# Performance work log

Measured on AMD Instinct MI355X. Metric: run time of the kernel, lower is better.

The kernel has to match this reference:

```python
import jax, jax.numpy as jnp
from jax import lax
import numpy as np

D_MODEL = 2048
BATCH = 1
SEQ = 16384
DEPTH = 2

D_FF = 5632
NORM_EPS = 1e-6
NEG = -1e30

A_HEADS = 4
A_DQK = 128
A_DV = 256
A_WIDTH = A_HEADS * A_DV
A_CHUNK = 64

B_HEADS = 8
B_Q_LORA = 384
B_KV_LORA = 256
B_NOPE = 128
B_ROPE = 64
B_DV = 128
B_QBLOCK = 128
ROPE_BASE = 10000.0

C_WIDTH = 1024
C_BLOCKS = 8
C_BLOCK_DIM = C_WIDTH // C_BLOCKS
C_CONV = 4
C_POW = 8.0

N_BRANCH = 3
BR_WIDTH = 1024

IN_SPLITS = (A_HEADS * A_DQK, A_HEADS * A_DQK, A_WIDTH, A_HEADS, A_HEADS, A_WIDTH,
             B_Q_LORA, B_KV_LORA, B_ROPE,
             C_WIDTH,
             N_BRANCH * D_MODEL)
N_IN = sum(IN_SPLITS)


def rmsnorm(x, g):
    xf = x.astype(jnp.float32)
    y = xf * lax.rsqrt(jnp.mean(xf * xf, axis=-1, keepdims=True) + NORM_EPS)
    return (y * g.astype(jnp.float32)).astype(x.dtype)


def swiglu(x, w_gate, w_up, w_down):
    return (jax.nn.silu(x @ w_gate) * (x @ w_up)) @ w_down


def apply_rope(x, cos, sin):
    xf = x.astype(jnp.float32)
    x1, x2 = jnp.split(xf, 2, axis=-1)
    return jnp.concatenate([x1 * cos - x2 * sin, x1 * sin + x2 * cos], axis=-1).astype(x.dtype)


def _to_chunks(t):
    b, s, h = t.shape[:3]
    t = t.reshape((b, s // A_CHUNK, A_CHUNK, h) + t.shape[3:])
    perm = (1, 0, 3, 2) + tuple(range(4, t.ndim))
    return t.transpose(perm)


def mlstm_chunkwise(q, k, v, i_pre, f_pre):
    b, s, h, _ = q.shape
    qf = q.astype(jnp.float32) * (A_DQK ** -0.5)
    kf = k.astype(jnp.float32)
    vf = v.astype(jnp.float32)
    log_i = i_pre.astype(jnp.float32)
    log_f = jax.nn.log_sigmoid(f_pre.astype(jnp.float32))
    xs = (_to_chunks(qf), _to_chunks(kf), _to_chunks(vf), _to_chunks(log_i), _to_chunks(log_f))
    causal = jnp.tril(jnp.ones((A_CHUNK, A_CHUNK), dtype=bool))

    def step(carry, inp):
        c_prev, n_prev, m_prev = carry
        qc, kc, vc, ic, lfc = inp
        bcum = jnp.cumsum(lfc, axis=-1)
        b_tot = bcum[..., -1]
        d_intra = bcum[..., :, None] - bcum[..., None, :] + ic[..., None, :]
        d_intra = jnp.where(causal, d_intra, NEG)
        d_inter = bcum + m_prev[..., None]
        m_t = jnp.maximum(jnp.max(d_intra, axis=-1), d_inter)
        w_intra = jnp.exp(d_intra - m_t[..., None])
        w_inter = jnp.exp(d_inter - m_t)
        sc = jnp.einsum('bhtd,bhsd->bhts', qc, kc) * w_intra
        num = (jnp.einsum('bhts,bhsv->bhtv', sc, vc)
               + w_inter[..., None] * jnp.einsum('bhtd,bhdv->bhtv', qc, c_prev))
        den = jnp.sum(sc, axis=-1) + w_inter * jnp.einsum('bhtd,bhd->bht', qc, n_prev)
        h_out = num / jnp.maximum(jnp.abs(den), jnp.exp(-m_t))[..., None]
        d_state = b_tot[..., None] - bcum + ic
        m_new = jnp.maximum(b_tot + m_prev, jnp.max(d_state, axis=-1))
        w_state = jnp.exp(d_state - m_new[..., None])
        w_prev = jnp.exp(b_tot + m_prev - m_new)
        c_new = w_prev[..., None, None] * c_prev + jnp.einsum('bhs,bhsd,bhsv->bhdv', w_state, kc, vc)
        n_new = w_prev[..., None] * n_prev + jnp.einsum('bhs,bhsd->bhd', w_state, kc)
        return (c_new, n_new, m_new), h_out

    init = (jnp.zeros((b, h, A_DQK, A_DV), jnp.float32),
            jnp.zeros((b, h, A_DQK), jnp.float32),
            jnp.full((b, h), NEG, jnp.float32))
    _, hs = lax.scan(step, init, xs)
    return hs.transpose(1, 0, 3, 2, 4).reshape(b, s, h, A_DV)


def mla_attention(q, k, v):
    b, s, h, dk = q.shape
    nb = s // B_QBLOCK
    scale = (B_NOPE + B_ROPE) ** -0.5
    qb = q.reshape(b, nb, B_QBLOCK, h, dk).transpose(1, 0, 2, 3, 4)
    kpos = jnp.arange(s)

    def block(args):
        qblk, start = args
        sc = jnp.einsum('bqhd,bkhd->bhqk', qblk, k).astype(jnp.float32) * scale
        qpos = start + jnp.arange(B_QBLOCK)
        sc = jnp.where(kpos[None, :] <= qpos[:, None], sc, NEG)
        p = jax.nn.softmax(sc, axis=-1)
        return jnp.einsum('bhqk,bkhd->bqhd', p.astype(v.dtype), v)

    out = lax.map(block, (qb, jnp.arange(nb) * B_QBLOCK))
    return out.transpose(1, 0, 2, 3, 4).reshape(b, s, h * B_DV)


def causal_depthwise_conv(x, w, bias):
    y = lax.conv_general_dilated(x, w[:, None, :].astype(x.dtype), window_strides=(1,),
                                 padding=[(C_CONV - 1, 0)],
                                 dimension_numbers=('NWC', 'WIO', 'NWC'),
                                 feature_group_count=x.shape[-1])
    return y + bias


def rg_lru(x, w_a, b_a, w_x, b_x, lam):
    b, s, c = x.shape
    xb = x.reshape(b, s, C_BLOCKS, C_BLOCK_DIM)
    r = jax.nn.sigmoid(jnp.einsum('bsnd,nde->bsne', xb, w_a).reshape(b, s, c) + b_a).astype(jnp.float32)
    gi = jax.nn.sigmoid(jnp.einsum('bsnd,nde->bsne', xb, w_x).reshape(b, s, c) + b_x).astype(jnp.float32)
    log_a = -C_POW * r * jax.nn.softplus(-lam.astype(jnp.float32))
    a = jnp.exp(log_a)
    u = jnp.sqrt(-jnp.expm1(2.0 * log_a)) * (gi * x.astype(jnp.float32))

    def combine(left, right):
        a1, b1 = left
        a2, b2 = right
        return a1 * a2, a2 * b1 + b2

    _, h = lax.associative_scan(combine, (a, u), axis=1)
    return h.astype(x.dtype)


def hybrid_layer(x, cos, sin, ffn1_norm, ffn1_w_gate, ffn1_w_up, ffn1_w_down, mix_norm, w_in,
                 mlstm_gate_bias, mlstm_out_norm, mla_q_norm, mla_w_uq, mla_kv_norm, mla_w_ukv,
                 lru_conv_w, lru_conv_b, lru_w_a, lru_b_a, lru_w_x, lru_b_x, lru_lambda,
                 w_branch, w_out, ffn2_norm, ffn2_w_gate, ffn2_w_up, ffn2_w_down):
    b, s, _ = x.shape
    x = x + 0.5 * swiglu(rmsnorm(x, ffn1_norm), ffn1_w_gate, ffn1_w_up, ffn1_w_down)

    u = rmsnorm(x, mix_norm)
    proj = u @ w_in
    offsets = np.cumsum(IN_SPLITS)[:-1].tolist()
    (a_q, a_k, a_v, a_i, a_f, a_o, b_cq, b_ckv, b_kr, c_x, gates) = jnp.split(proj, offsets, axis=-1)

    h_a = mlstm_chunkwise(a_q.reshape(b, s, A_HEADS, A_DQK), a_k.reshape(b, s, A_HEADS, A_DQK),
                          a_v.reshape(b, s, A_HEADS, A_DV),
                          a_i + mlstm_gate_bias[:A_HEADS], a_f + mlstm_gate_bias[A_HEADS:])
    h_a = rmsnorm(h_a, mlstm_out_norm.reshape(A_HEADS, A_DV)).reshape(b, s, A_WIDTH)
    y_a = (jax.nn.sigmoid(a_o.astype(jnp.float32)) * h_a).astype(x.dtype)

    q = (rmsnorm(b_cq, mla_q_norm) @ mla_w_uq).reshape(b, s, B_HEADS, B_NOPE + B_ROPE)
    q_nope, q_rope = jnp.split(q, [B_NOPE], axis=-1)
    q_rope = apply_rope(q_rope, cos[None, :, None, :], sin[None, :, None, :])
    kv = (rmsnorm(b_ckv, mla_kv_norm) @ mla_w_ukv).reshape(b, s, B_HEADS, B_NOPE + B_DV)
    k_nope, v_b = jnp.split(kv, [B_NOPE], axis=-1)
    k_rope = apply_rope(b_kr, cos[None], sin[None])
    k_b = jnp.concatenate([k_nope, jnp.broadcast_to(k_rope[:, :, None, :], (b, s, B_HEADS, B_ROPE))], axis=-1)
    q_b = jnp.concatenate([q_nope, q_rope], axis=-1)
    y_b = mla_attention(q_b, k_b, v_b)

    xc = causal_depthwise_conv(c_x, lru_conv_w, lru_conv_b)
    y_c = rg_lru(xc, lru_w_a, lru_b_a, lru_w_x, lru_b_x, lru_lambda)

    branches = jnp.stack([y_a, y_b, y_c], axis=2)
    proj_b = jnp.einsum('bsjc,jcd->bsjd', branches, w_branch)
    g = jax.nn.sigmoid(gates.reshape(b, s, N_BRANCH, D_MODEL))
    z = jnp.sum(g * proj_b, axis=2)
    x = x + z @ w_out

    x = x + 0.5 * swiglu(rmsnorm(x, ffn2_norm), ffn2_w_gate, ffn2_w_up, ffn2_w_down)
    return x


def setup_inputs(seed: int = 0) -> dict:
    key = jax.random.key(seed)
    ks = jax.random.split(key, 32)
    f32 = jnp.float32
    L = DEPTH

    def nrm(k, shape, fan_in):
        return jax.random.normal(k, shape, f32) * (fan_in ** -0.5)

    def gain(k, shape):
        return 1.0 + 0.01 * jax.random.normal(k, shape, f32)

    f_bias = jnp.linspace(3.0, 6.0, A_HEADS, dtype=f32)[None, :] + 0.01 * jax.random.normal(ks[7], (L, A_HEADS), f32)
    i_bias = 0.1 * jax.random.normal(ks[8], (L, A_HEADS), f32)
    a8 = jax.random.uniform(ks[20], (L, C_WIDTH), f32, 0.9, 0.999)
    a_base = a8 ** (1.0 / C_POW)
    lam = jnp.log(a_base) - jnp.log1p(-a_base)
    return {
        "x": jax.random.normal(ks[0], (BATCH, SEQ, D_MODEL), f32),
        "ffn1_norm": gain(ks[1], (L, D_MODEL)),
        "ffn1_w_gate": nrm(ks[2], (L, D_MODEL, D_FF), D_MODEL),
        "ffn1_w_up": nrm(ks[3], (L, D_MODEL, D_FF), D_MODEL),
        "ffn1_w_down": nrm(ks[4], (L, D_FF, D_MODEL), D_FF),
        "mix_norm": gain(ks[5], (L, D_MODEL)),
        "w_in": nrm(ks[6], (L, D_MODEL, N_IN), D_MODEL),
        "mlstm_gate_bias": jnp.concatenate([i_bias, f_bias], axis=-1),
        "mlstm_out_norm": gain(ks[9], (L, A_WIDTH)),
        "mla_q_norm": gain(ks[10], (L, B_Q_LORA)),
        "mla_w_uq": nrm(ks[11], (L, B_Q_LORA, B_HEADS * (B_NOPE + B_ROPE)), B_Q_LORA),
        "mla_kv_norm": gain(ks[12], (L, B_KV_LORA)),
        "mla_w_ukv": nrm(ks[13], (L, B_KV_LORA, B_HEADS * (B_NOPE + B_DV)), B_KV_LORA),
        "lru_conv_w": nrm(ks[14], (L, C_CONV, C_WIDTH), C_CONV),
        "lru_conv_b": 0.01 * jax.random.normal(ks[15], (L, C_WIDTH), f32),
        "lru_w_a": nrm(ks[16], (L, C_BLOCKS, C_BLOCK_DIM, C_BLOCK_DIM), C_BLOCK_DIM),
        "lru_b_a": 0.01 * jax.random.normal(ks[17], (L, C_WIDTH), f32),
        "lru_w_x": nrm(ks[18], (L, C_BLOCKS, C_BLOCK_DIM, C_BLOCK_DIM), C_BLOCK_DIM),
        "lru_b_x": 0.01 * jax.random.normal(ks[19], (L, C_WIDTH), f32),
        "lru_lambda": lam,
        "w_branch": nrm(ks[21], (L, N_BRANCH, BR_WIDTH, D_MODEL), BR_WIDTH),
        "w_out": nrm(ks[22], (L, D_MODEL, D_MODEL), D_MODEL),
        "ffn2_norm": gain(ks[23], (L, D_MODEL)),
        "ffn2_w_gate": nrm(ks[24], (L, D_MODEL, D_FF), D_MODEL),
        "ffn2_w_up": nrm(ks[25], (L, D_MODEL, D_FF), D_MODEL),
        "ffn2_w_down": nrm(ks[26], (L, D_FF, D_MODEL), D_FF),
        "final_norm": gain(ks[27], (D_MODEL,)),
    }


def reference(x, ffn1_norm, ffn1_w_gate, ffn1_w_up, ffn1_w_down, mix_norm, w_in,
              mlstm_gate_bias, mlstm_out_norm, mla_q_norm, mla_w_uq, mla_kv_norm, mla_w_ukv,
              lru_conv_w, lru_conv_b, lru_w_a, lru_b_a, lru_w_x, lru_b_x, lru_lambda,
              w_branch, w_out, ffn2_norm, ffn2_w_gate, ffn2_w_up, ffn2_w_down, final_norm):
    s = x.shape[1]
    pos = jnp.arange(s, dtype=jnp.float32)
    inv_freq = jnp.power(ROPE_BASE, -jnp.arange(0, B_ROPE, 2, dtype=jnp.float32) / B_ROPE)
    ang = pos[:, None] * inv_freq[None, :]
    cos, sin = jnp.cos(ang), jnp.sin(ang)
    for l in range(DEPTH):
        x = hybrid_layer(x, cos, sin, ffn1_norm[l], ffn1_w_gate[l], ffn1_w_up[l], ffn1_w_down[l],
                         mix_norm[l], w_in[l], mlstm_gate_bias[l], mlstm_out_norm[l],
                         mla_q_norm[l], mla_w_uq[l], mla_kv_norm[l], mla_w_ukv[l],
                         lru_conv_w[l], lru_conv_b[l], lru_w_a[l], lru_b_a[l], lru_w_x[l], lru_b_x[l],
# ... rest of the reference not shown
```

## Files before the change

### kernel.hip

```cpp
#include <hip/hip_runtime.h>
#include <hip/hip_cooperative_groups.h>
#include <cstdio>
#include <cstdint>
namespace cg = cooperative_groups;

#define DI __device__ __forceinline__
#define LAS __attribute__((address_space(3)))
typedef unsigned short bf16_t;
typedef short bf16x8 __attribute__((ext_vector_type(8)));
typedef short s16x4 __attribute__((ext_vector_type(4)));
typedef float f32x2 __attribute__((ext_vector_type(2)));
typedef float f32x4 __attribute__((ext_vector_type(4)));
typedef float f32x16 __attribute__((ext_vector_type(16)));
typedef unsigned u32x2 __attribute__((ext_vector_type(2)));
typedef unsigned u32x4 __attribute__((ext_vector_type(4)));
typedef __bf16 bf16x2_t __attribute__((ext_vector_type(2)));

constexpr int S = 16384, DM = 2048, FF = 5632, NIN = 10952, NP = 11008;
constexpr float EPS = 1e-6f;
constexpr int PC_Q = 0, PC_K = 512, PC_V = 1024, PC_O = 2048, PC_CQ = 3072, PC_CKV = 3456, PC_KR = 3712, PC_CX = 3776, PC_G = 4800, PC_I = 10944, PC_F = 10948;
constexpr float MQS = 0.08838834764831845f;
constexpr float AQS = 0.07216878364870322f * 1.4426950408889634f;

constexpr size_t MiB = 1u << 20;
// ... 570 lines not shown
        for (int c0 = 0; c0 < 256; c0 += 32) {
            bf16_t dn[32];
            const int cn = c0 + 32 < 256 ? c0 + 32 : c0;
#pragma unroll
            for (int i = 0; i < 32; ++i) dn[i] = pp[(size_t)(cn + i) * 131072];
            asm volatile("" ::: "memory");
#pragma unroll
            for (int i = 0; i < 32; ++i) { pp[(size_t)(c0 + i) * 131072] = f2bf(st); st = dec[hh * 256 + c0 + i] * st + inj[hh * 256 + c0 + i] * bf2f(d[i]); }
            asm volatile("" ::: "memory");
#pragma unroll
            for (int i = 0; i < 32; ++i) d[i] = dn[i];
        }
    }
    if (blockIdx.x == gridDim.x - 1) { const int hh = tid >> 7; float* pp = SMALL + SM_DN + tid; float st = 0.f;
#pragma unroll 1
        for (int c0 = 0; c0 < 256; c0 += 32) {
            float d[32];
#pragma unroll
            for (int i = 0; i < 32; ++i) d[i] = pp[(c0 + i) * 512];
            asm volatile("" ::: "memory");
#pragma unroll
            for (int i = 0; i < 32; ++i) { pp[(c0 + i) * 512] = st; st = dec[hh * 256 + c0 + i] * st + inj[hh * 256 + c0 + i] * d[i]; }
            asm volatile("" ::: "memory");
        } }
    __syncthreads();
}
DI void mlstm_c(LAS unsigned char* smem, const bf16_t* P, const float* gbias, const float* onorm, const bf16_t* CS, const float* SMALL, bf16_t* Y) {
    const int tid = opaque_tid(), lane = tid & 63, wid = tid >> 6, l31 = lane & 31, h = lane >> 5, q4 = (lane & 15) >> 2, p4 = lane & 3, blk = (lane >> 4) & 1;
    LAS float* sbc = (LAS float*)smem; LAS float* sav = sbc + 64; LAS float* snp = sbc + 128; LAS float* sx = sbc + 256;
    LAS unsigned char* Qs = smem + 2048;
    LAS unsigned char* Ks = Qs + 17408;
    LAS unsigned char* Vs = Ks + 17408;
    const int tb = wid & 1, dvq = wid >> 1, t = 32 * tb + l31, pr = pi32(l31);
    u32x4 qpre[2], kpre[2], vpre[4]; bf16_t gipre = 0, gfpre = 0; float nppre = 0.f, mppre = 0.f;
#define MC_LOAD(u_) do { const int c_ = (u_) >> 2, hh_ = (u_) & 3; const size_t r0_ = (size_t)c_ * 64; \
        _Pragma("unroll") for (int i = 0; i < 2; ++i) { const int id = tid + 512 * i, s_ = id >> 4, d8 = (id & 15) * 8; \
            qpre[i] = *(const u32x4*)(P + (r0_ + s_) * NP + PC_Q + hh_ * 128 + d8); kpre[i] = *(const u32x4*)(P + (r0_ + s_) * NP + PC_K + hh_ * 128 + d8); } \
        _Pragma("unroll") for (int i = 0; i < 4; ++i) { const int id = tid + 512 * i, s_ = id >> 5, d8 = (id & 31) * 8; vpre[i] = *(const u32x4*)(P + (r0_ + s_) * NP + PC_V + hh_ * 256 + d8); } \
        if (wid == 0) { const bf16_t* r_ = P + (r0_ + lane) * NP; gipre = r_[PC_I + hh_]; gfpre = r_[PC_F + hh_]; } \
        if (tid >= 64 && tid < 192) nppre = SMALL[SM_DN + (u_) * 128 + tid - 64]; \
        mppre = SMALL[SM_MPREV + (u_)]; } while (0)
    if ((int)blockIdx.x < 1024) MC_LOAD((int)blockIdx.x);
    for (int uid = blockIdx.x; uid < 1024; uid += gridDim.x) {
        const int c = uid >> 2, hh = uid & 3; const size_t row0 = (size_t)c * 64;
        if (wid == 0) {
            const float li = bf2f(gipre) + gbias[hh], lf = logsigmoid_(bf2f(gfpre) + gbias[4 + hh]);
            const float bc = wave_incl_scan(lf, lane);
            sbc[lane] = bc; sav[lane] = li - bc;
        }
        if (tid >= 64 && tid < 192) snp[tid - 64] = nppre;
#pragma unroll
        for (int i = 0; i < 2; ++i) { const int id = tid + 512 * i, s = id >> 4, d8 = (id & 15) * 8;
            *(LAS u32x4*)(Qs + s * 272 + d8 * 2) = qpre[i]; *(LAS u32x4*)(Ks + s * 272 + d8 * 2) = kpre[i]; }
#pragma unroll
        for (int i = 0; i < 4; ++i) { const int id = tid + 512 * i, s = id >> 5, d8 = (id & 31) * 8; *(LAS u32x4*)(Vs + s * 576 + d8 * 2) = vpre[i]; }
        const float mprev = mppre;
        __syncthreads();
        if (uid + (int)gridDim.x < 1024) MC_LOAD(uid + (int)gridDim.x);
        bf16x8 qf[8];
#pragma unroll
        for (int ks = 0; ks < 8; ++ks) qf[ks] = *(const LAS bf16x8*)(Qs + t * 272 + (16 * ks + 8 * h) * 2);
        f32x16 st0, st1;
#pragma unroll
        for (int i = 0; i < 16; ++i) { st0[i] = 0.f; st1[i] = 0.f; }
#pragma unroll
        for (int ks = 0; ks < 8; ++ks) { const bf16x8 a0 = *(const LAS bf16x8*)(Ks + pr * 272 + (16 * ks + 8 * h) * 2); st0 = mfma32(a0, qf[ks], st0);
            if (tb) { const bf16x8 a1 = *(const LAS bf16x8*)(Ks + (32 + pr) * 272 + (16 * ks + 8 * h) * 2); st1 = mfma32(a1, qf[ks], st1); } }
        const float bt = sbc[t];
        float mx = -1e30f;
#pragma unroll
        for (int i = 0; i < 16; ++i) { const int s = 16 * (i >> 3) + 8 * h + (i & 7); if (s <= t) mx = fmaxf(mx, sav[s]); if (tb) mx = fmaxf(mx, (s + 32 <= t) ? sav[s + 32] : -1e30f); }
        mx = fmaxf(mx, __shfl_xor(mx, 32));
        const float mt = bt + fmaxf(mprev, mx);
        float den = 0.f;
#pragma unroll
        for (int i = 0; i < 16; ++i) { const int s = 16 * (i >> 3) + 8 * h + (i & 7);
            const float w0 = (s <= t) ? __expf(bt + sav[s] - mt) * MQS : 0.f; st0[i] *= w0; den += st0[i];
            const float w1 = (tb && (s + 32 <= t)) ? __expf(bt + sav[s + 32] - mt) * MQS : 0.f; st1[i] *= w1; den += st1[i]; }
        den += __shfl_xor(den, 32);
        float qn = 0.f;
#pragma unroll
        for (int ks = 0; ks < 8; ++ks)
#pragma unroll
            for (int j = 0; j < 8; ++j) qn += bf2f((bf16_t)qf[ks][j]) * snp[16 * ks + 8 * h + j];
        qn += __shfl_xor(qn, 32);
        const float wi = expf(bt + mprev - mt) * MQS;
        den += wi * qn;
        const float dinv = 1.f / fmaxf(fabsf(den), expf(-mt));
        bf16x8 pf[4];
        pf[0] = pack8(st0[0], st0[1], st0[2], st0[3], st0[4], st0[5], st0[6], st0[7]); pf[1] = pack8(st0[8], st0[9], st0[10], st0[11], st0[12], st0[13], st0[14], st0[15]);
        pf[2] = pack8(st1[0], st1[1], st1[2], st1[3], st1[4], st1[5], st1[6], st1[7]); pf[3] = pack8(st1[8], st1[9], st1[10], st1[11], st1[12], st1[13], st1[14], st1[15]);
        float hv[2][16]; float ss = 0.f;
#pragma unroll
        for (int db = 0; db < 2; ++db) { const int dvb = 2 * dvq + db;
            f32x16 a1, a2;
#pragma unroll
            for (int i = 0; i < 16; ++i) { a1[i] = 0.f; a2[i] = 0.f; }
#pragma unroll
            for (int sb = 0; sb < 2; ++sb)
#pragma unroll
                for (int kk = 0; kk < 2; ++kk) { if (sb <= tb) { const bf16x8 vf = tr_frag(Vs + (32 * sb + 16 * kk + 8 * h + q4) * 576 + (32 * dvb + 16 * blk) * 2 + 8 * p4, 576); a1 = mfma32(vf, pf[2 * sb + kk], a1); } }
            const bf16_t* cp = CS + (size_t)uid * 32768 + (32 * dvb + l31) * 128 + 8 * h;
#pragma unroll
            for (int ks = 0; ks < 8; ++ks) { const bf16x8 cf = *(const bf16x8*)(cp + 16 * ks); a2 = mfma32(cf, qf[ks], a2); }
#pragma unroll
            for (int i = 0; i < 16; ++i) { const float v = (a1[i] + wi * a2[i]) * dinv; hv[db][i] = v; ss += v * v; }
        }
        ss += __shfl_xor(ss, 32);
        if (h == 0) sx[(tb * 4 + dvq) * 32 + l31] = ss;
        __syncthreads();
        const float tot = (sx[(tb * 4 + 0) * 32 + l31] + sx[(tb * 4 + 1) * 32 + l31]) + (sx[(tb * 4 + 2) * 32 + l31] + sx[(tb * 4 + 3) * 32 + l31]);
        const float rstd = 1.f / sqrtf(tot * (1.f / 256.f) + EPS);
        f32x4 gnv[2][4]; u32x2 ogv[2][4];
#pragma unroll
        for (int db = 0; db < 2; ++db)
#pragma unroll
            for (int g = 0; g < 4; ++g) { const int col = hh * 256 + 32 * (2 * dvq + db) + 8 * g + 4 * h; gnv[db][g] = *(const f32x4*)(onorm + col); ogv[db][g] = *(const u32x2*)(P + (row0 + t) * NP + PC_O + col); }
        __builtin_amdgcn_sched_barrier(0);
#pragma unroll
        for (int db = 0; db < 2; ++db)
#pragma unroll
            for (int g = 0; g < 4; ++g) { const int col = hh * 256 + 32 * (2 * dvq + db) + 8 * g + 4 * h;
                const f32x4 gn = gnv[db][g]; const u32x2 og = ogv[db][g];
                const float o0 = hv[db][4 * g] * rstd * gn.x * sigmoidf_(bflo(og.x)), o1 = hv[db][4 * g + 1] * rstd * gn.y * sigmoidf_(bfhi(og.x));
                const float o2 = hv[db][4 * g + 2] * rstd * gn.z * sigmoidf_(bflo(og.y)), o3 = hv[db][4 * g + 3] * rstd * gn.w * sigmoidf_(bfhi(og.y));
                u32x2 w; w.x = pk2(o0, o1); w.y = pk2(o2, o3); *(u32x2*)(Y + (row0 + t) * 3072 + col) = w; }
        __syncthreads();
    }
#undef MC_LOAD
}

DI void attn_unit(LAS unsigned char* smem, int hh, int qb, const bf16_t* Q, const bf16_t* KN, const bf16_t* P, const bf16_t* VT, bf16_t* Y) {
    const int tid = opaque_tid(), lane = tid & 63, wid = __builtin_amdgcn_readfirstlane(tid >> 6), l31 = lane & 31, h = lane >> 5;
    LAS unsigned char* Kb = smem; LAS unsigned char* Vb = smem + 51200;
    const int q0 = qb * 256, qw = q0 + 32 * wid, q = qw + l31, NT = 4 * qb + 4;
    bf16x8 qf[12];
#pragma unroll
    for (int ks = 0; ks < 12; ++ks) qf[ks] = *(const bf16x8*)(Q + (size_t)q * 1536 + hh * 192 + 16 * ks + 8 * h);
    f32x16 o[4];
#pragma unroll
    for (int d = 0; d < 4; ++d)
#pragma unroll
        for (int i = 0; i < 16; ++i) o[d][i] = 0.f;
    float mref = 0.f, lrun = 0.f; bool first = true;
    const bf16_t* ksrc0; const bf16_t* ksrc2; const bf16_t* vsrc0; int kdst0, kdst2, vdst0;
    { const int row = tid >> 4, ch = tid & 15; ksrc0 = KN + (size_t)row * 1024 + hh * 128 + 8 * ch; kdst0 = row * 400 + ch * 16; }
    { const int row = tid >> 3, ch = tid & 7; ksrc2 = P + (size_t)row * NP + PC_KR + 8 * ch; kdst2 = row * 400 + 256 + ch * 16; }
    { const int d = tid >> 3, ch = tid & 7; vsrc0 = VT + (size_t)(hh * 128 + d) * S + 8 * ch; vdst0 = d * 144 + ch * 16; }
    u32x4 kr[3], vr[2];
#define ATT_LOAD(tt) do { kr[0] = *(const u32x4*)(ksrc0 + (size_t)(tt) * 65536); kr[1] = *(const u32x4*)(ksrc0 + (size_t)(tt) * 65536 + 32 * 1024); kr[2] = *(const u32x4*)(ksrc2 + (size_t)(tt) * (64 * NP)); \
        vr[0] = *(const u32x4*)(vsrc0 + (size_t)(tt) * 64); vr[1] = *(const u32x4*)(vsrc0 + (size_t)(tt) * 64 + (size_t)64 * S); } while (0)
#define ATT_WRITE(kbuf, vslot) do { *(LAS u32x4*)(Kb + (kbuf) * 25600 + kdst0) = kr[0]; *(LAS u32x4*)(Kb + (kbuf) * 25600 + kdst0 + 32 * 400) = kr[1]; *(LAS u32x4*)(Kb + (kbuf) * 25600 + kdst2) = kr[2]; \
        *(LAS u32x4*)(Vb + (vslot) * 18432 + vdst0) = vr[0]; *(LAS u32x4*)(Vb + (vslot) * 18432 + vdst0 + 64 * 144) = vr[1]; } while (0)
#define ATT_BAR() do { asm volatile("s_waitcnt lgkmcnt(0)" ::: "memory"); __builtin_amdgcn_s_barrier(); asm volatile("" ::: "memory"); } while (0)
    ATT_LOAD(0);
    ATT_WRITE(0, 0);
    ATT_BAR();
    const int koff = pi32(l31) * 400 + 16 * h, voff = l31 * 144 + 16 * h;
#define SB() __builtin_amdgcn_sched_barrier(0)
#define KFR(kb, ks, b) (*(const LAS bf16x8*)((kb) + (b) * 32 * 400 + (ks) * 32))
#define VFR(vb, d, kk) (*(const LAS bf16x8*)((vb) + (d) * 32 * 144 + (kk) * 32))
    int vs = 0;
    for (int t = 0; t < NT; ++t) {
        const int kc = t & 1, vn = vs == 2 ? 0 : vs + 1;
        if (t + 1 < NT) ATT_LOAD(t + 1);
        if (64 * t <= qw + 31) {
            LAS const unsigned char* kb = Kb + kc * 25600 + koff; LAS const unsigned char* vb = Vb + vs * 18432 + voff;
            f32x16 s0, s1;
#pragma unroll
            for (int i = 0; i < 16; ++i) { s0[i] = 0.f; s1[i] = 0.f; }
            bf16x8 fa[4], fb[4];
            fa[0] = KFR(kb, 0, 0); fa[1] = KFR(kb, 0, 1); fa[2] = KFR(kb, 1, 0); fa[3] = KFR(kb, 1, 1); SB();
#pragma unroll
            for (int st = 0; st < 6; st += 2) {
                fb[0] = KFR(kb, 2 * st + 2, 0); fb[1] = KFR(kb, 2 * st + 2, 1); fb[2] = KFR(kb, 2 * st + 3, 0); fb[3] = KFR(kb, 2 * st + 3, 1); SB();
                s0 = mfma32(fa[0], qf[2 * st], s0); s1 = mfma32(fa[1], qf[2 * st], s1); s0 = mfma32(fa[2], qf[2 * st + 1], s0); s1 = mfma32(fa[3], qf[2 * st + 1], s1); SB();
                if (st + 2 < 6) { fa[0] = KFR(kb, 2 * st + 4, 0); fa[1] = KFR(kb, 2 * st + 4, 1); fa[2] = KFR(kb, 2 * st + 5, 0); fa[3] = KFR(kb, 2 * st + 5, 1); }
                else { fa[0] = VFR(vb, 0, 0); fa[1] = VFR(vb, 0, 1); fa[2] = VFR(vb, 0, 2); fa[3] = VFR(vb, 0, 3); }
                SB();
                s0 = mfma32(fb[0], qf[2 * st + 2], s0); s1 = mfma32(fb[1], qf[2 * st + 2], s1); s0 = mfma32(fb[2], qf[2 * st + 3], s0); s1 = mfma32(fb[3], qf[2 * st + 3], s1); SB();
            }
            if (64 * t + 63 > qw) {
#pragma unroll
                for (int i = 0; i < 16; ++i) { const int kv = 64 * t + 16 * (i >> 3) + 8 * h + (i & 7); if (kv > q) s0[i] = -1e30f; if (kv + 32 > q) s1[i] = -1e30f; }
            }
            float mx = fmaxf(s0[0], s1[0]);
#pragma unroll
            for (int i = 1; i < 16; ++i) mx = fmaxf(mx, fmaxf(s0[i], s1[i]));
            mx = fmaxf(mx, __shfl_xor(mx, 32));
            if (first || __any(mx - mref > 8.f)) {
                const float dl = first ? mx : fmaxf(mx - mref, 0.f);
                mref += dl;
                if (!first) { const float f = __builtin_amdgcn_exp2f(-dl); lrun *= f;
#pragma unroll
                    for (int d = 0; d < 4; ++d)
#pragma unroll
                        for (int i = 0; i < 16; ++i) o[d][i] *= f; }
                first = false; }
            float rs = 0.f;
#pragma unroll
            for (int i = 0; i < 16; ++i) { s0[i] = __builtin_amdgcn_exp2f(s0[i] - mref); s1[i] = __builtin_amdgcn_exp2f(s1[i] - mref); rs += s0[i] + s1[i]; }
            lrun += rs;
            bf16x8 pf[4];
            pf[0] = pack8(s0[0], s0[1], s0[2], s0[3], s0[4], s0[5], s0[6], s0[7]); pf[1] = pack8(s0[8], s0[9], s0[10], s0[11], s0[12], s0[13], s0[14], s0[15]);
            pf[2] = pack8(s1[0], s1[1], s1[2], s1[3], s1[4], s1[5], s1[6], s1[7]); pf[3] = pack8(s1[8], s1[9], s1[10], s1[11], s1[12], s1[13], s1[14], s1[15]);
            SB();
            fb[0] = VFR(vb, 1, 0); fb[1] = VFR(vb, 1, 1); fb[2] = VFR(vb, 1, 2); fb[3] = VFR(vb, 1, 3); SB();
            o[0] = mfma32(fa[0], pf[0], o[0]); o[0] = mfma32(fa[1], pf[1], o[0]); o[0] = mfma32(fa[2], pf[2], o[0]); o[0] = mfma32(fa[3], pf[3], o[0]); SB();
            fa[0] = VFR(vb, 2, 0); fa[1] = VFR(vb, 2, 1); fa[2] = VFR(vb, 2, 2); fa[3] = VFR(vb, 2, 3); SB();
            o[1] = mfma32(fb[0], pf[0], o[1]); o[1] = mfma32(fb[1], pf[1], o[1]); o[1] = mfma32(fb[2], pf[2], o[1]); o[1] = mfma32(fb[3], pf[3], o[1]); SB();
            fb[0] = VFR(vb, 3, 0); fb[1] = VFR(vb, 3, 1); fb[2] = VFR(vb, 3, 2); fb[3] = VFR(vb, 3, 3); SB();
            o[2] = mfma32(fa[0], pf[0], o[2]); o[2] = mfma32(fa[1], pf[1], o[2]); o[2] = mfma32(fa[2], pf[2], o[2]); o[2] = mfma32(fa[3], pf[3], o[2]); SB();
            o[3] = mfma32(fb[0], pf[0], o[3]); o[3] = mfma32(fb[1], pf[1], o[3]); o[3] = mfma32(fb[2], pf[2], o[3]); o[3] = mfma32(fb[3], pf[3], o[3]); SB();
        }
        if (t + 1 < NT) ATT_WRITE(kc ^ 1, vn);
        ATT_BAR();
        vs = vn;
    }
#undef SB
#undef KFR
#undef VFR
#undef ATT_LOAD
#undef ATT_WRITE
#undef ATT_BAR
    lrun += __shfl_xor(lrun, 32);
    const float inv = 1.f / lrun;
    bf16_t* yp = Y + (size_t)q * 3072 + 1024 + hh * 128 + 4 * h;
#pragma unroll
    for (int d = 0; d < 4; ++d)
#pragma unroll
        for (int g = 0; g < 4; ++g) { u32x2 w; w.x = pk2(o[d][4 * g] * inv, o[d][4 * g + 1] * inv); w.y = pk2(o[d][4 * g + 2] * inv, o[d][4 * g + 3] * inv); *(u32x2*)(yp + 32 * d + 8 * g) = w; }
}

#define XB_TMO      128
#define XB_XCNT(j)  (256  + 64 * (j))
#define XB_XSUB(j)  (1280 + 64 * (j))
#define XB_XGEN(j)  (2304 + 64 * (j))
#define XB_TOP      3328
#define XB_TOPGEN   3392
#define XCD_BAR_WORDS 3456
#define XB_SPIN_CAP (1u << 23)
DI unsigned xb_ld(unsigned* p)              { return __hip_atomic_load(p, __ATOMIC_RELAXED, __HIP_MEMORY_SCOPE_AGENT); }
DI unsigned xb_add(unsigned* p, unsigned v) { return __hip_atomic_fetch_add(p, v, __ATOMIC_RELAXED, __HIP_MEMORY_SCOPE_AGENT); }
DI unsigned xb_xcc_id() { return (unsigned)__builtin_amdgcn_s_getreg((3 << 11) | 20) & 0xFu; }
#define XB_SPIN(cond, bar) do { unsigned _sp = 0; while (cond) { __builtin_amdgcn_s_sleep(1); \
    if ((++_sp & 255u) == 0u) { if (xb_ld(&(bar)[XB_TMO])) break; if (_sp > XB_SPIN_CAP) { atomicAdd(&(bar)[XB_TMO], 1u); break; } } } } while (0)
struct XcdBarrier { unsigned* bar; unsigned x; volatile LAS unsigned* st; };
DI XcdBarrier xcd_barrier_post(unsigned* bar, volatile LAS unsigned* st) {
    XcdBarrier b; b.bar = bar; b.x = xb_xcc_id(); b.st = st;
    if (threadIdx.x == 0) (void)xb_add(&bar[XB_XCNT(b.x)], 1u);
    return b;
}
DI void xcd_barrier_complete(unsigned* bar, unsigned x, unsigned& nloc, unsigned& nx) {
    const unsigned G = gridDim.x * gridDim.y * gridDim.z;
    unsigned sum, cnt, mine, sp = 0u;
    for (;;) {
        sum = 0u; cnt = 0u; mine = 0u;
#pragma unroll
        for (unsigned j = 0; j < 16; ++j) { const unsigned c = xb_ld(&bar[XB_XCNT(j)]); sum += c; cnt += (c > 0u) ? 1u : 0u; mine = (j == x) ? c : mine; }
        if (sum == G) break;
        __builtin_amdgcn_s_sleep(1);
        if ((++sp & 255u) == 0u) { if (xb_ld(&bar[XB_TMO])) break; if (sp > XB_SPIN_CAP) { atomicAdd(&bar[XB_TMO], 1u); break; } }
    }
    nloc = mine > 0u ? mine : 1u; nx = cnt > 0u ? cnt : 1u;
}
DI void xcd_barrier(const XcdBarrier& b) {
    asm volatile("s_waitcnt vmcnt(0)" ::: "memory");
    __syncthreads();
    if (threadIdx.x == 0) {
        unsigned* bar = b.bar;
        __builtin_amdgcn_s_waitcnt(0);
        unsigned nloc = b.st[0], nx = b.st[1];
        if (nloc == 0u) { xcd_barrier_complete(bar, b.x, nloc, nx); b.st[0] = nloc; b.st[1] = nx; }
        const unsigned old = xb_add(&bar[XB_XSUB(b.x)], 1u);
        const unsigned gen = old / nloc;
        if (old + 1u == (gen + 1u) * nloc) {
            __builtin_amdgcn_fence(__ATOMIC_RELEASE, "agent");
            asm volatile("s_waitcnt vmcnt(0)" ::: "memory");
            const unsigned og = xb_add(&bar[XB_TOP], 1u);
            const unsigned tg = og / nx;
            if (og + 1u == (tg + 1u) * nx) xb_add(&bar[XB_TOPGEN], 1u);
            else XB_SPIN(xb_ld(&bar[XB_TOPGEN]) == tg, bar);
            __builtin_amdgcn_fence(__ATOMIC_ACQUIRE, "agent");
            xb_add(&bar[XB_XGEN(b.x)], 1u);
            asm volatile("s_waitcnt vmcnt(0)" ::: "memory");
        } else {
            XB_SPIN(xb_ld(&bar[XB_XGEN(b.x)]) == gen, bar);
            __builtin_amdgcn_fence(__ATOMIC_ACQUIRE, "agent");
            asm volatile("s_waitcnt vmcnt(0)" ::: "memory");
        }
    }
    __syncthreads();
}

struct Params { const float* in[27]; float* out; unsigned char* ws; };

__global__ void __launch_bounds__(512, 2) mega_fwd(Params p) {
    extern __shared__ __attribute__((aligned(16))) unsigned char smem_raw[];
    LAS unsigned char* smem = (LAS unsigned char*)smem_raw;
    cg::grid_group grid = cg::this_grid();
    const int G = gridDim.x, bx = blockIdx.x;
    { const int t0 = opaque_tid(); if (t0 < 128) ((LAS unsigned*)(smem + 131072))[t0] = 0u; }
    __syncthreads();
    XcdBarrier bar = xcd_barrier_post((unsigned*)(p.ws + WS_CTL), (volatile LAS unsigned*)(smem + 131072) + 8);
    unsigned char* ws = p.ws;
    f32x2* TAB = (f32x2*)(ws + WS_TAB); float* SMALL = (float*)(ws + WS_SMALL);
    bf16_t* WFFGU = (bf16_t*)(ws + WS_WFFGU); bf16_t* WFFD = (bf16_t*)(ws + WS_WFFD); bf16_t* WIN = (bf16_t*)(ws + WS_WIN); bf16_t* WUQ = (bf16_t*)(ws + WS_WUQ);
    bf16_t* WUKV = (bf16_t*)(ws + WS_WUKV); bf16_t* WLRU = (bf16_t*)(ws + WS_WLRU); bf16_t* WBR = (bf16_t*)(ws + WS_WBR); bf16_t* WOUT = (bf16_t*)(ws + WS_WOUT);
    bf16_t* XN = (bf16_t*)(ws + WS_XN); bf16_t* P = (bf16_t*)(ws + WS_P); bf16_t* Hb = P; bf16_t* Qb = (bf16_t*)(ws + WS_Q); bf16_t* KN = (bf16_t*)(ws + WS_KN);
    bf16_t* VT = (bf16_t*)(ws + WS_VT); bf16_t* Y = (bf16_t*)(ws + WS_Y); bf16_t* XC = (bf16_t*)(ws + WS_XC); bf16_t* CS = (bf16_t*)(ws + WS_CS);

    for (int i = bx * 512 + opaque_tid(); i < S * 32; i += G * 512) { const int t = i >> 5, j = i & 31; const float ang = (float)t * INVF[j];
        double r = (double)ang * 0.15915494309189535; r -= __builtin_floor(r); const float fr = (float)r;
        TAB[i] = (f32x2){__builtin_amdgcn_cosf(fr), __builtin_amdgcn_sinf(fr)}; }

#pragma unroll 1
    for (int hl = 0; hl < 4; ++hl) {
        const int l = hl >> 1, second = hl & 1;
        const float* xin = hl == 0 ? p.in[0] : p.out;
        {
            const int nmat = second ? 3 : 26; int rot = 0;
#pragma unroll 1
            for (int mi = 0; mi < nmat; ++mi) {
                const float* src; int K, N, map; bf16_t* dst;
                if (mi == 0) { src = p.in[second ? 23 : 2] + (size_t)l * DM * FF; K = DM; N = FF; map = 1; dst = WFFGU; }
                else if (mi == 1) { src = p.in[second ? 24 : 3] + (size_t)l * DM * FF; K = DM; N = FF; map = 2; dst = WFFGU; }
                else if (mi == 2) { src = p.in[second ? 25 : 4] + (size_t)l * DM * FF; K = FF; N = DM; map = 0; dst = WFFD; }
                else if (mi == 3) { src = p.in[6] + (size_t)l * DM * NIN; K = DM; N = NIN; map = 3; dst = WIN; }
                else if (mi == 4) { src = p.in[10] + (size_t)l * 384 * 1536; K = 384; N = 1536; map = 4; dst = WUQ; }
                else if (mi == 5) { src = p.in[12] + (size_t)l * 256 * 2048; K = 256; N = 2048; map = 5; dst = WUKV; }
                else if (mi < 22) { const int k = mi - 6, n = k >> 1, wx = k & 1; src = p.in[wx ? 17 : 15] + (size_t)l * 131072 + n * 16384; K = 128; N = 128; map = 0; dst = WLRU + (size_t)(n * 256 + wx * 128) * 128; }
                else if (mi < 25) { const int j = mi - 22; src = p.in[20] + (size_t)l * 3 * 1024 * 2048 + (size_t)j * 1024 * 2048; K = 1024; N = 2048; map = 0; dst = WBR + (size_t)j * 2048 * 1024; }
                else { src = p.in[21] + (size_t)l * DM * DM; K = DM; N = DM; map = 0; dst = WOUT; }
                convert_mat(src, K, N, dst, map, rot);
            }
            rmsnorm_rows(xin, p.in[second ? 22 : 1] + l * DM, XN);
        }
        if (hl == 0) grid.sync(); else xcd_barrier(bar);
        { pg8::Gemm g{XN, WFFGU, S, 2 * FF, DM, DM, DM, 0}; pg8::StaticOrder so; so.init(S, 2 * FF, G, bx); pg8::EpiSwiglu E{Hb}; pg8::gemm_phase(smem, g, so, E); }
        xcd_barrier(bar);
        { pg8::Gemm g{Hb, WFFD, S, DM, FF, FF, FF, 0}; pg8::StaticOrder so; so.init(S, DM, G, bx); pg8::EpiRes E{xin, p.out, 0.5f}; pg8::gemm_phase(smem, g, so, E); }
        xcd_barrier(bar);
        if (!second) {
            const float* gbias = p.in[7] + l * 8;
            rmsnorm_rows(p.out, p.in[5] + l * DM, XN);
            xcd_barrier(bar);
            { pg8::Gemm g{XN, WIN, S, NP, DM, DM, DM, 0}; pg8::StaticOrder so; so.init(S, NP, G, bx); pg8::EpiStore E{P, NP}; pg8::gemm_phase(smem, g, so, E); }
            xcd_barrier(bar);
            if (bx == G - 1) { const float* lam = p.in[19] + l * 1024; for (int ch = opaque_tid(); ch < 1024; ch += 512) SMALL[SM_SP + ch] = -8.f * log1pf(expf(-lam[ch])); }
            mlstm_a(smem, P, gbias, CS, SMALL);
            prep_rows(P, p.in[9] + l * 384, p.in[11] + l * 256, p.in[13] + l * 4096, p.in[14] + l * 1024, TAB, XC);
            xcd_barrier(bar);
            mlstm_b(smem, CS, SMALL);
            { pg8::Gemm g{P + PC_CQ, WUQ, S, 1536, 384, NP, 384, 0}; pg8::StaticOrder so; so.init(S, 1536, G, bx); pg8::EpiQ E{Qb, TAB}; pg8::gemm_phase(smem, g, so, E); }
#pragma unroll 1
            for (int gi = 0; gi < 2; ++gi) {
                pg8::Gemm g; pg8::StaticOrder so; pg8::EpiStore E;
                if (gi == 0) { g = pg8::Gemm{P + PC_CKV, WUKV, S, 1024, 256, NP, 256, 0}; so.init(S, 1024, G, bx); E = pg8::EpiStore{KN, 1024}; }
                else { g = pg8::Gemm{WUKV + 1024 * 256, P + PC_CKV, 1024, S, 256, 256, NP, 0}; so.init(1024, S, G, bx); E = pg8::EpiStore{VT, S}; }
                pg8::gemm_phase(smem, g, so, E);
            }
            { pg8::Gemm g{XC, WLRU, S, 2048, 128, 1024, 128, 128}; pg8::StaticOrder so; so.init(S, 2048, G, bx); pg8::EpiLru E{XC, P + PC_CX, p.in[16] + l * 1024, p.in[18] + l * 1024, SMALL + SM_SP}; pg8::gemm_phase(smem, g, so, E); }
            xcd_barrier(bar);
            mlstm_c(smem, P, gbias, p.in[8] + l * 1024, CS, SMALL, Y);
            lru_p1(P + PC_CX, XC, SMALL + SM_CA, SMALL + SM_CH);
            xcd_barrier(bar);
            lru_p2(SMALL + SM_CA, SMALL + SM_CH, SMALL + SM_CARRY);
            for (int item = bx; item < 256; item += G) { const int hh = item & 7, pp = item >> 3;
#pragma unroll 1
                for (int half = 0; half < 2; ++half) attn_unit(smem, hh, half ? 63 - pp : pp, Qb, KN, P, VT, Y); }
            xcd_barrier(bar);
            lru_p3(P + PC_CX, XC, SMALL + SM_CARRY, Y);
#pragma unroll 1
            for (int j = 0; j < 3; ++j) {
                if (j == 2) xcd_barrier(bar);
                pg8::Gemm g{Y + j * 1024, WBR + (size_t)j * 2048 * 1024, S, DM, 1024, 3072, 1024, 0}; pg8::StaticOrder so; so.init(S, DM, G, bx); pg8::EpiMerge E{XN, P + PC_G + j * 2048, j == 0}; pg8::gemm_phase(smem, g, so, E);
            }
            xcd_barrier(bar);
            { pg8::Gemm g{XN, WOUT, S, DM, DM, DM, DM, 0}; pg8::StaticOrder so; so.init(S, DM, G, bx); pg8::EpiRes E{p.out, p.out, 1.0f}; pg8::gemm_phase(smem, g, so, E); }
            xcd_barrier(bar);
        }
    }
    final_norm_rows(p.out, p.in[26]);
}

constexpr int LDS_BYTES = 143360;

extern "C" void kernel_launch(void* const* d_in, const int* in_sizes, int n_in, void* d_out, int out_size, void* d_ws, size_t ws_size, hipStream_t stream) {
    static int grid = 0;
    if (grid == 0) {
        if (n_in != 27 || out_size != S * DM || ws_size < WS_END) { fprintf(stderr, "kernel_launch: unexpected problem (n_in %d out %d ws %zu, need %zu)\n", n_in, out_size, ws_size, (size_t)WS_END); grid = -1; return; }
        int dev = 0, cus = 0, per_cu = 0;
        hipGetDevice(&dev); hipDeviceGetAttribute(&cus, hipDeviceAttributeMultiprocessorCount, dev);
        if (hipFuncSetAttribute((const void*)mega_fwd, hipFuncAttributeMaxDynamicSharedMemorySize, LDS_BYTES) != hipSuccess) { fprintf(stderr, "kernel_launch: hipFuncSetAttribute failed\n"); grid = -1; return; }
        if (hipOccupancyMaxActiveBlocksPerMultiprocessor(&per_cu, (const void*)mega_fwd, 512, LDS_BYTES) != hipSuccess || per_cu < 1) { fprintf(stderr, "kernel_launch: occupancy query says %d\n", per_cu); per_cu = 1; }
        (void)hipGetLastError();
        grid = cus * (per_cu > 1 ? 1 : per_cu);
    }
    if (grid < 0) return;
    if (hipMemsetAsync((char*)d_ws + WS_CTL, 0, CTL_BYTES, stream) != hipSuccess) { fprintf(stderr, "kernel_launch: memset failed\n"); return; }
    Params p{};
    for (int i = 0; i < 27; ++i) p.in[i] = (const float*)d_in[i];
    p.out = (float*)d_out; p.ws = (unsigned char*)d_ws;
    void* args[] = {&p};
    hipError_t e = hipLaunchCooperativeKernel((const void*)mega_fwd, dim3(grid), dim3(512), args, LDS_BYTES, stream);
    if (e != hipSuccess) fprintf(stderr, "cooperative launch failed: %s (grid %d)\n", hipGetErrorString(e), grid);
}
```

Before: 8.543 ms.

## Overlap next-stage weight conversion with GEMM phases and zero barrier words in-kernel

Only the first half-layer still converts all fp32 weights to bf16 up front. Every later half-layer's weights are converted during earlier GEMM phases, once each target buffer is no longer being read. Blocks split into two groups: one converts before its GEMM tiles and the other after, so the weight streaming can hide behind compute-bound matrix work. The host memset of the barrier control words is replaced by block 0 zeroing them before the first grid sync, with barrier posting deferred until after that sync. This removes a separate launch, but correctness now depends on the buffer-reuse ordering and on the in-kernel barrier initialisation.

```diff
diff --git a/kernel.hip b/kernel.hip
--- a/kernel.hip
+++ b/kernel.hip
@@ -896,7 +896,8 @@
     const int G = gridDim.x, bx = blockIdx.x;
     { const int t0 = opaque_tid(); if (t0 < 128) ((LAS unsigned*)(smem + 131072))[t0] = 0u; }
     __syncthreads();
-    XcdBarrier bar = xcd_barrier_post((unsigned*)(p.ws + WS_CTL), (volatile LAS unsigned*)(smem + 131072) + 8);
+    XcdBarrier bar; bar.bar = (unsigned*)(p.ws + WS_CTL); bar.x = 0; bar.st = (volatile LAS unsigned*)(smem + 131072) + 8;
+    if (bx == 0) { unsigned* cw = (unsigned*)(p.ws + WS_CTL); for (int i = opaque_tid(); i < XCD_BAR_WORDS; i += 512) cw[i] = 0u; }
     unsigned char* ws = p.ws;
     f32x2* TAB = (f32x2*)(ws + WS_TAB); float* SMALL = (float*)(ws + WS_SMALL);
     bf16_t* WFFGU = (bf16_t*)(ws + WS_WFFGU); bf16_t* WFFD = (bf16_t*)(ws + WS_WFFD); bf16_t* WIN = (bf16_t*)(ws + WS_WIN); bf16_t* WUQ = (bf16_t*)(ws + WS_WUQ);
@@ -912,34 +913,44 @@
     for (int hl = 0; hl < 4; ++hl) {
         const int l = hl >> 1, second = hl & 1;
         const float* xin = hl == 0 ? p.in[0] : p.out;
+#define CONVERT_RANGE(cl, csec, lo, hi) do { int rot = 0; _Pragma("unroll 1") for (int mi = (lo); mi < (hi); ++mi) { \
+            const float* src; int K, N, map; bf16_t* dst; \
+            if (mi == 0) { src = p.in[(csec) ? 23 : 2] + (size_t)(cl) * DM * FF; K = DM; N = FF; map = 1; dst = WFFGU; } \
+            else if (mi == 1) { src = p.in[(csec) ? 24 : 3] + (size_t)(cl) * DM * FF; K = DM; N = FF; map = 2; dst = WFFGU; } \
+            else if (mi == 2) { src = p.in[(csec) ? 25 : 4] + (size_t)(cl) * DM * FF; K = FF; N = DM; map = 0; dst = WFFD; } \
+            else if (mi == 3) { src = p.in[6] + (size_t)(cl) * DM * NIN; K = DM; N = NIN; map = 3; dst = WIN; } \
+            else if (mi == 4) { src = p.in[10] + (size_t)(cl) * 384 * 1536; K = 384; N = 1536; map = 4; dst = WUQ; } \
+            else if (mi == 5) { src = p.in[12] + (size_t)(cl) * 256 * 2048; K = 256; N = 2048; map = 5; dst = WUKV; } \
+            else if (mi < 22) { const int k = mi - 6, n = k >> 1, wx = k & 1; src = p.in[wx ? 17 : 15] + (size_t)(cl) * 131072 + n * 16384; K = 128; N = 128; map = 0; dst = WLRU + (size_t)(n * 256 + wx * 128) * 128; } \
+            else if (mi < 25) { const int j = mi - 22; src = p.in[20] + (size_t)(cl) * 3 * 1024 * 2048 + (size_t)j * 1024 * 2048; K = 1024; N = 2048; map = 0; dst = WBR + (size_t)j * 2048 * 1024; } \
+            else { src = p.in[21] + (size_t)(cl) * DM * DM; K = DM; N = DM; map = 0; dst = WOUT; } \
+            convert_mat(src, K, N, dst, map, rot); } } while (0)
+        const int grp = (bx >> 3) & 1;
         {
-            const int nmat = second ? 3 : 26; int rot = 0;
-#pragma unroll 1
-            for (int mi = 0; mi < nmat; ++mi) {
-                const float* src; int K, N, map; bf16_t* dst;
-                if (mi == 0) { src = p.in[second ? 23 : 2] + (size_t)l * DM * FF; K = DM; N = FF; map = 1; dst = WFFGU; }
-                else if (mi == 1) { src = p.in[second ? 24 : 3] + (size_t)l * DM * FF; K = DM; N = FF; map = 2; dst = WFFGU; }
-                else if (mi == 2) { src = p.in[second ? 25 : 4] + (size_t)l * DM * FF; K = FF; N = DM; map = 0; dst = WFFD; }
-                else if (mi == 3) { src = p.in[6] + (size_t)l * DM * NIN; K = DM; N = NIN; map = 3; dst = WIN; }
-                else if (mi == 4) { src = p.in[10] + (size_t)l * 384 * 1536; K = 384; N = 1536; map = 4; dst = WUQ; }
-                else if (mi == 5) { src = p.in[12] + (size_t)l * 256 * 2048; K = 256; N = 2048; map = 5; dst = WUKV; }
-                else if (mi < 22) { const int k = mi - 6, n = k >> 1, wx = k & 1; src = p.in[wx ? 17 : 15] + (size_t)l * 131072 + n * 16384; K = 128; N = 128; map = 0; dst = WLRU + (size_t)(n * 256 + wx * 128) * 128; }
-                else if (mi < 25) { const int j = mi - 22; src = p.in[20] + (size_t)l * 3 * 1024 * 2048 + (size_t)j * 1024 * 2048; K = 1024; N = 2048; map = 0; dst = WBR + (size_t)j * 2048 * 1024; }
-                else { src = p.in[21] + (size_t)l * DM * DM; K = DM; N = DM; map = 0; dst = WOUT; }
-                convert_mat(src, K, N, dst, map, rot);
-            }
+            if (hl == 0) CONVERT_RANGE(0, 0, 0, 26);
             rmsnorm_rows(xin, p.in[second ? 22 : 1] + l * DM, XN);
         }
-        if (hl == 0) grid.sync(); else xcd_barrier(bar);
-        { pg8::Gemm g{XN, WFFGU, S, 2 * FF, DM, DM, DM, 0}; pg8::StaticOrder so; so.init(S, 2 * FF, G, bx); pg8::EpiSwiglu E{Hb}; pg8::gemm_phase(smem, g, so, E); }
+        if (hl == 0) { grid.sync(); bar = xcd_barrier_post((unsigned*)(p.ws + WS_CTL), (volatile LAS unsigned*)(smem + 131072) + 8); } else xcd_barrier(bar);
+        { pg8::Gemm g{XN, WFFGU, S, 2 * FF, DM, DM, DM, 0}; pg8::StaticOrder so; so.init(S, 2 * FF, G, bx); pg8::EpiSwiglu E{Hb};
+          const int c_lo = hl == 1 ? 3 : 2, c_hi = hl == 1 ? 26 : (hl == 2 ? 3 : 2);
+          if (grp == 0) CONVERT_RANGE(1, 0, c_lo, c_hi);
+          pg8::gemm_phase(smem, g, so, E);
+          if (grp == 1) CONVERT_RANGE(1, 0, c_lo, c_hi); }
         xcd_barrier(bar);
-        { pg8::Gemm g{Hb, WFFD, S, DM, FF, FF, FF, 0}; pg8::StaticOrder so; so.init(S, DM, G, bx); pg8::EpiRes E{xin, p.out, 0.5f}; pg8::gemm_phase(smem, g, so, E); }
+        { pg8::Gemm g{Hb, WFFD, S, DM, FF, FF, FF, 0}; pg8::StaticOrder so; so.init(S, DM, G, bx); pg8::EpiRes E{xin, p.out, 0.5f};
+          const int nl = (hl + 1) >> 1, ns = (hl + 1) & 1, c_hi = hl < 3 ? 2 : 0;
+          if (grp == 0) CONVERT_RANGE(nl, ns, 0, c_hi);
+          pg8::gemm_phase(smem, g, so, E);
+          if (grp == 1) CONVERT_RANGE(nl, ns, 0, c_hi); }
         xcd_barrier(bar);
         if (!second) {
             const float* gbias = p.in[7] + l * 8;
             rmsnorm_rows(p.out, p.in[5] + l * DM, XN);
             xcd_barrier(bar);
-            { pg8::Gemm g{XN, WIN, S, NP, DM, DM, DM, 0}; pg8::StaticOrder so; so.init(S, NP, G, bx); pg8::EpiStore E{P, NP}; pg8::gemm_phase(smem, g, so, E); }
+            { pg8::Gemm g{XN, WIN, S, NP, DM, DM, DM, 0}; pg8::StaticOrder so; so.init(S, NP, G, bx); pg8::EpiStore E{P, NP};
+              if (grp == 0) CONVERT_RANGE(l, 1, 2, 3);
+              pg8::gemm_phase(smem, g, so, E);
+              if (grp == 1) CONVERT_RANGE(l, 1, 2, 3); }
             xcd_barrier(bar);
             if (bx == G - 1) { const float* lam = p.in[19] + l * 1024; for (int ch = opaque_tid(); ch < 1024; ch += 512) SMALL[SM_SP + ch] = -8.f * log1pf(expf(-lam[ch])); }
             mlstm_a(smem, P, gbias, CS, SMALL);
@@ -992,7 +1003,6 @@
         grid = cus * (per_cu > 1 ? 1 : per_cu);
     }
     if (grid < 0) return;
-    if (hipMemsetAsync((char*)d_ws + WS_CTL, 0, CTL_BYTES, stream) != hipSuccess) { fprintf(stderr, "kernel_launch: memset failed\n"); return; }
     Params p{};
     for (int i = 0; i < 27; ++i) p.in[i] = (const float*)d_in[i];
     p.out = (float*)d_out; p.ws = (unsigned char*)d_ws;
```

Measured after the change: 8.536 ms. No clear change (-0.1%).
